# Optimization experiments

Measured on AMD Instinct MI355X. Metric: run time of the kernel, lower is better.

Reference implementation:

```python
"""Hybrid decoder layer: parallel DSA-style indexer-selected sparse attention and
FoX-style forgetting attention over the same RMS-normalised input, merged by
per-channel sigmoid gates (Griffin-style) and one output projection, then a
SwiGLU FFN and a gated per-layer input embedding, then a final RMSNorm.

Inputs:  x (BATCH, SEQ, D_MODEL) f32, p (DEPTH, BATCH, SEQ, 256) f32,
         positions (BATCH, SEQ) int32, per-layer parameters stacked on DEPTH.
Output:  (BATCH, SEQ, D_MODEL).
"""
import jax
import jax.numpy as jnp
from jax import lax
import numpy as np

D_MODEL = 2048
BATCH = 2
SEQ = 4096
DEPTH = 1

HEAD_DIM = 128
HA = 8
HA_KV = 2
H_IDX = 16
D_IDX = 64
TOPK_MAX = 256
HB = 8
ROPE_THETA = 500000.0
ROT_A = HEAD_DIM // 4
ROT_IDX = D_IDX // 4
Q_BLOCK = 128
D_FF = -(-8 * D_MODEL // (3 * 256)) * 256
D_PLE = 256
EPS = 1e-6
NEG_INF = float('-inf')

SPLIT_SIZES = (
    HA * HEAD_DIM,
    HA_KV * HEAD_DIM,
    HA_KV * HEAD_DIM,
    H_IDX * D_IDX,
    D_IDX,
    H_IDX,
    HB * HEAD_DIM,
    HB * HEAD_DIM,
    HB * HEAD_DIM,
    HB,
    D_MODEL,
    D_MODEL,
)
N_IN = sum(SPLIT_SIZES)


def rmsnorm(x, g):
    xf = x.astype(jnp.float32)
    xf = xf * lax.rsqrt(jnp.mean(xf * xf, axis=-1, keepdims=True) + EPS)
    return (xf * g.astype(jnp.float32)).astype(x.dtype)


def partial_rope(x, pos, rot):
    half = rot // 2
    inv_freq = ROPE_THETA ** (-jnp.arange(half, dtype=jnp.float32) / half)
    ang = pos.astype(jnp.float32)[:, :, None] * inv_freq
    cos = jnp.cos(ang)[:, :, None, :]
    sin = jnp.sin(ang)[:, :, None, :]
    x1 = x[..., :half].astype(jnp.float32)
    x2 = x[..., half:rot].astype(jnp.float32)
    rotated = jnp.concatenate([x1 * cos - x2 * sin, x2 * cos + x1 * sin], axis=-1).astype(x.dtype)
    return jnp.concatenate([rotated, x[..., rot:]], axis=-1)


def to_blocks(a):
    b, t = a.shape[:2]
    return jnp.moveaxis(a.reshape(b, t // Q_BLOCK, Q_BLOCK, *a.shape[2:]), 1, 0)


def from_blocks(a):
    a = jnp.moveaxis(a, 0, 1)
    return a.reshape(a.shape[0], a.shape[1] * a.shape[2], *a.shape[3:])


def dsa_sparse_attention(q, k, v, q_idx, k_idx, w_idx, top_k):
    t_len = q.shape[1]
    group = HA // HA_KV
    scale = HEAD_DIM ** -0.5
    key_pos = jnp.arange(t_len)
    t_blocks = key_pos.reshape(t_len // Q_BLOCK, Q_BLOCK)
    gather = jax.vmap(lambda table, idx: table[idx])

    def block(args):
        qb, qib, wib, tb = args
        nb = qb.shape[0]
        dots = jnp.einsum('bqhd,bsd->bqhs', qib, k_idx).astype(jnp.float32)
        score = jnp.einsum('bqh,bqhs->bqs', wib.astype(jnp.float32), jax.nn.relu(dots))
        causal = key_pos[None, :] <= tb[:, None]
        score = jnp.where(causal[None], score, NEG_INF)
        _, sel = lax.top_k(score, top_k)
        valid = sel <= tb[None, :, None]
        k_sel = gather(k, sel)
        v_sel = gather(v, sel)
        qg = qb.reshape(nb, Q_BLOCK, HA_KV, group, HEAD_DIM)
        logits = jnp.einsum('bqngd,bqsnd->bqngs', qg, k_sel).astype(jnp.float32) * scale
        logits = jnp.where(valid[:, :, None, None, :], logits, NEG_INF)
        prob = jax.nn.softmax(logits, axis=-1).astype(v.dtype)
        out = jnp.einsum('bqngs,bqsnd->bqngd', prob, v_sel)
        return out.reshape(nb, Q_BLOCK, HA * HEAD_DIM)

    out = lax.map(block, (to_blocks(q), to_blocks(q_idx), to_blocks(w_idx), t_blocks))
    return from_blocks(out)


def forgetting_attention(q, k, v, log_fcum):
    t_len = q.shape[1]
    scale = HEAD_DIM ** -0.5
    key_pos = jnp.arange(t_len)
    t_blocks = key_pos.reshape(t_len // Q_BLOCK, Q_BLOCK)
    c_keys = jnp.swapaxes(log_fcum, 1, 2)

    def block(args):
        qb, cb, tb = args
        nb = qb.shape[0]
        logits = jnp.einsum('bqhd,bshd->bhqs', qb, k).astype(jnp.float32) * scale
        logits = logits + jnp.swapaxes(cb, 1, 2)[..., None] - c_keys[:, :, None, :]
        causal = key_pos[None, :] <= tb[:, None]
        logits = jnp.where(causal[None, None], logits, NEG_INF)
        prob = jax.nn.softmax(logits, axis=-1).astype(v.dtype)
        out = jnp.einsum('bhqs,bshd->bqhd', prob, v)
        return out.reshape(nb, Q_BLOCK, HB * HEAD_DIM)

    out = lax.map(block, (to_blocks(q), to_blocks(log_fcum), t_blocks))
    return from_blocks(out)


def setup_inputs(seed: int = 0) -> dict:
    key = jax.random.key(seed)
    ks = jax.random.split(key, 17)
    f32 = jnp.float32

    def normal(k, shape, fan_in):
        return jax.random.normal(k, shape, f32) * fan_in ** -0.5

    def gain(k, shape):
        return 1.0 + 0.05 * jax.random.normal(k, shape, f32)

    wa = HA * HEAD_DIM
    wb = HB * HEAD_DIM
    return {
        'x': jax.random.normal(ks[0], (BATCH, SEQ, D_MODEL), f32),
        'p': jax.random.normal(ks[1], (DEPTH, BATCH, SEQ, D_PLE), f32),
        'positions': jnp.broadcast_to(jnp.arange(SEQ, dtype=jnp.int32), (BATCH, SEQ)),
        'g_mix': gain(ks[2], (DEPTH, D_MODEL)),
        'w_in': normal(ks[3], (DEPTH, D_MODEL, N_IN), D_MODEL),
        'b_f': 1.0 + 0.5 * jax.random.normal(ks[4], (DEPTH, HB), f32),
        'w_o_a': normal(ks[5], (DEPTH, wa, D_MODEL), wa),
        'w_o_b': normal(ks[6], (DEPTH, wb, D_MODEL), wb),
        'w_out': normal(ks[7], (DEPTH, D_MODEL, D_MODEL), D_MODEL),
        'g_ffn': gain(ks[8], (DEPTH, D_MODEL)),
        'w_ffn_gate': normal(ks[9], (DEPTH, D_MODEL, D_FF), D_MODEL),
        'w_ffn_up': normal(ks[10], (DEPTH, D_MODEL, D_FF), D_MODEL),
        'w_ffn_down': normal(ks[11], (DEPTH, D_FF, D_MODEL), D_FF),
        'g_ple': gain(ks[12], (DEPTH, D_MODEL)),
        'w_ple_gate': normal(ks[13], (DEPTH, D_MODEL, D_MODEL), D_MODEL),
        'w_ple_proj': normal(ks[14], (DEPTH, D_PLE, D_MODEL), D_PLE),
        'g_final': gain(ks[15], (D_MODEL,)),
    }


def reference(x, p, positions, g_mix, w_in, b_f, w_o_a, w_o_b, w_out, g_ffn,
              w_ffn_gate, w_ffn_up, w_ffn_down, g_ple, w_ple_gate, w_ple_proj, g_final):
    b, t_len, _ = x.shape
    top_k = min(TOPK_MAX, t_len // 4)
    split_at = [int(s) for s in np.cumsum(SPLIT_SIZES)[:-1]]
    for i in range(DEPTH):
        h = rmsnorm(x, g_mix[i])
        proj = h @ w_in[i]
        (q_a, k_a, v_a, q_i, k_i, w_i, q_b, k_b, v_b, f_b, gate_a, gate_b) = jnp.split(proj, split_at, axis=-1)

        q_a = partial_rope(q_a.reshape(b, t_len, HA, HEAD_DIM), positions, ROT_A)
        k_a = partial_rope(k_a.reshape(b, t_len, HA_KV, HEAD_DIM), positions, ROT_A)
        v_a = v_a.reshape(b, t_len, HA_KV, HEAD_DIM)
        q_i = partial_rope(q_i.reshape(b, t_len, H_IDX, D_IDX), positions, ROT_IDX)
        k_i = partial_rope(k_i[:, :, None, :], positions, ROT_IDX)[:, :, 0, :]
        w_i = w_i * (H_IDX ** -0.5 * D_IDX ** -0.5)
        out_a = dsa_sparse_attention(q_a, k_a, v_a, q_i, k_i, w_i, top_k)

        log_f = jax.nn.log_sigmoid(f_b.astype(jnp.float32) + b_f[i].astype(jnp.float32))
        log_fcum = jnp.cumsum(log_f, axis=1)
        out_b = forgetting_attention(q_b.reshape(b, t_len, HB, HEAD_DIM),
                                     k_b.reshape(b, t_len, HB, HEAD_DIM),
                                     v_b.reshape(b, t_len, HB, HEAD_DIM), log_fcum)

        y_a = out_a @ w_o_a[i]
        y_b = out_b @ w_o_b[i]
        mixed = jax.nn.sigmoid(gate_a) * y_a + jax.nn.sigmoid(gate_b) * y_b
        x = x + mixed @ w_out[i]

        h = rmsnorm(x, g_ffn[i])
        x = x + (jax.nn.silu(h @ w_ffn_gate[i]) * (h @ w_ffn_up[i])) @ w_ffn_down[i]

        h = rmsnorm(x, g_ple[i])
        x = x + jax.nn.sigmoid(h @ w_ple_gate[i]) * (p[i] @ w_ple_proj[i])
    return rmsnorm(x, g_final)
```

## Files before the change

kernel.hip:

```cpp
#include <hip/hip_runtime.h>
#include <hip/hip_cooperative_groups.h>
#include <stdint.h>
#include <cstdio>

#define LAS __attribute__((address_space(3)))
typedef _Float16 h16;
typedef _Float16 h16x8 __attribute__((ext_vector_type(8)));
typedef _Float16 h16x4 __attribute__((ext_vector_type(4)));
typedef _Float16 h16x2 __attribute__((ext_vector_type(2)));
typedef float f32x4 __attribute__((ext_vector_type(4)));
typedef float f32x2 __attribute__((ext_vector_type(2)));
typedef unsigned u32x4 __attribute__((ext_vector_type(4)));
typedef unsigned u32x2 __attribute__((ext_vector_type(2)));
typedef unsigned long long u64;
__device__ __forceinline__ int lane_id() { int r; asm volatile("v_mbcnt_lo_u32_b32 %0, -1, 0\n\tv_mbcnt_hi_u32_b32 %0, -1, %0" : "=v"(r)); return r; }

constexpr int NBATCH = 2, T = 4096, MTOK = NBATCH * T, DM = 2048;
constexpr int HA = 8, HAKV = 2, HIDX = 16, DIDX = 64, HB = 8, HD = 128;
constexpr int N_IN = 9816, N_INP = 9984, DFF = 5632, DPLE = 256, TOPK = 256;
constexpr float EPS = 1e-6f;
constexpr float ATT_SCALE = 0.08838834764831845f;

constexpr size_t MiB = 1u << 20;
constexpr size_t WS_CTL = 0;
constexpr size_t WS_RS = 512 * 1024;
constexpr size_t WS_ROPE = 1 * MiB;
constexpr size_t WS_CB = 3 * MiB;
constexpr size_t WS_LOGF = 3 * MiB + 512 * 1024;
constexpr size_t WS_MASK = 4 * MiB;
constexpr size_t WS_WIN = 8 * MiB;
constexpr size_t WS_OUTA = 8 * MiB, WS_OUTB = 24 * MiB, WS_P16 = 40 * MiB;
constexpr size_t WS_WOA = 47 * MiB, WS_WOB = 51 * MiB, WS_WOUT = 55 * MiB, WS_WGU = 63 * MiB, WS_WDN = 107 * MiB, WS_WPG = 129 * MiB, WS_WPP = 137 * MiB;
constexpr size_t WS_QA = 138 * MiB, WS_KA = 154 * MiB, WS_VA = 158 * MiB, WS_QI = 162 * MiB, WS_KI = 178 * MiB, WS_WI = 179 * MiB;
constexpr size_t WS_QB = 180 * MiB, WS_KB = 196 * MiB, WS_VB = 212 * MiB, WS_SIGA = 228 * MiB, WS_SIGB = 260 * MiB, WS_NBQ = 292 * MiB, WS_END = 296 * MiB;
constexpr size_t WS_MIXED = WS_QB;
constexpr size_t WS_H2 = WS_QA;
constexpr size_t WS_ACT = WS_QB;
constexpr size_t WS_PP = WS_QB;

namespace pg8 {
constexpr int BM = 256, BK = 64, HALF = 128, HTB = HALF * BK * 2, STAGE_BYTES = 8 * HTB, NXCD = 8, WGM = 4;
__host__ __device__ __forceinline__ int lds_byte(int r, int c) { const int st = (r >> 4) * 2 + (c >> 5), rr = r & 15, cc = c & 31, ob = rr * 64 + cc * 2; return st * 1024 + (ob ^ (((ob >> 9) & 1) << 5)); }
__host__ __device__ __forceinline__ int perm32(int rho) { const int n = rho >> 4, i = rho & 15; return 8 * (i >> 2) + 4 * n + (i & 3); }
__host__ __device__ __forceinline__ void stage_rc(int b, int& R, int& C) { const int st = b / 1024, sb = b % 1024, swz = sb ^ (((sb >> 9) & 1) << 5); R = (st >> 1) * 16 + swz / 64; C = (st & 1) * 32 + (swz % 64) / 2; }
struct Unit { int pm, pn; };
struct Gemm { const h16* A; const h16* Bt; int M, N, K; };
struct StaticOrder {
    int nM, nN, nwg, G, c;
    __host__ __device__ void init(int M, int N, int G_, int c_) { nM = M / BM; nN = N / BM; nwg = nM * nN; G = G_; c = c_; }
    __host__ __device__ bool next(int i, Unit& u) const {
        const long L = (long)i * G + c; if (L >= nwg) return false;
        int wgid = (int)L; { const int q = nwg / NXCD, r = nwg % NXCD, xcd = wgid % NXCD, off = wgid / NXCD; wgid = (xcd < r ? xcd * (q + 1) : r * (q + 1) + (xcd - r) * q) + off; }
        const int nig = WGM * nN, gid = wgid / nig, fm = gid * WGM, gsz = (nM - fm) < WGM ? (nM - fm) : WGM;
// ... 153 lines not shown
                                const size_t off = is_q ? WS_QI + ((size_t)row * 1024 + ((pn - 6) * 4 + 2 * bj + (wc >> 1)) * 64) * 2 : WS_KI + ((size_t)row * 64) * 2;
                                h16* dst = (h16*)(ws + off);
                                if ((wc & 1) == 0) {
                                    f32x4 pr;
#pragma unroll
                                    for (int j = 0; j < 4; ++j) pr[j] = __shfl_xor(v0[j], 32);
                                    const f32x4 c = *(const f32x4*)(rp + 32 + 4 * (fq & 1)), s = *(const f32x4*)(rp + 40 + 4 * (fq & 1));
                                    v0 = (fq < 2) ? (v0 * c - pr * s) : (v0 * c + pr * s);
                                }
                                st4h(dst + dd, v0); st4h(dst + dd + 16, v1);
                            } else if (wc == 2) {
                                *(f32x4*)((float*)(ws + WS_WI) + (size_t)row * 16 + 4 * fq) = v0 * 0.03125f;
                                if (fq < 2) { const f32x4 bf = *(const f32x4*)(b_f + 4 * fq); f32x4 o;
#pragma unroll
                                    for (int j = 0; j < 4; ++j) o[j] = logsigmoidf_(v1[j] + bf[j]);
                                    *(f32x4*)((float*)(ws + WS_LOGF) + (size_t)row * 8 + 4 * fq) = o; }
                            }
                        }
                    } else if (pn < 23) {
                        const int q = pn - 11, which = q >> 2, head = (q & 3) * 2 + bj;
                        h16* dst = (h16*)(ws + WS_QB + (size_t)which * (WS_KB - WS_QB)) + ((size_t)(b * HB + head) * T + t) * HD;
                        st8h(dst + d8, v0, v1);
                    } else {
                        const int q = pn - 23; const int col = (q & 7) * 256 + 128 * bj + d8;
                        h16* base = (h16*)(ws + WS_SIGA + (size_t)(q >> 3) * (WS_SIGB - WS_SIGA));
#pragma unroll
                        for (int j = 0; j < 4; ++j) { v0[j] = sigmoidf_(v0[j]); v1[j] = sigmoidf_(v1[j]); }
                        st8h(base + (size_t)row * DM + col, v0, v1);
                    }
                }
            }
// ... 517 lines not shown
}
template <int VB>
__device__ __forceinline__ void pv_tile(f32x16* o, int vb0, s16x8 pa0, s16x8 pa1, s16x8 pa2, s16x8 pa3) {
#define TRRD(dst, off) asm volatile("ds_read_b64_tr_b16 %0, %1 offset:%2" : "=&v"(dst) : "v"(vb0), "i"(off) : "memory")
#define PV_D0(d0) do { s16x4 l0, l1, l2, l3, h0, h1, h2, h3; constexpr int b_ = VB * SHM_V + v_rd_off(d0, 0, 0); \
        TRRD(l0, b_); TRRD(h0, b_ + 2048); TRRD(l1, b_ + 4096); TRRD(h1, b_ + 6144); TRRD(l2, b_ + 8192); TRRD(h2, b_ + 10240); TRRD(l3, b_ + 12288); TRRD(h3, b_ + 14336); \
        asm volatile("s_waitcnt lgkmcnt(0)" ::: "memory"); SBAR();   \
        o[d0] = mfma16(pa0, (s16x8){l0[0], l0[1], l0[2], l0[3], h0[0], h0[1], h0[2], h0[3]}, o[d0]);   \
        o[d0] = mfma16(pa1, (s16x8){l1[0], l1[1], l1[2], l1[3], h1[0], h1[1], h1[2], h1[3]}, o[d0]);   \
        o[d0] = mfma16(pa2, (s16x8){l2[0], l2[1], l2[2], l2[3], h2[0], h2[1], h2[2], h2[3]}, o[d0]);   \
        o[d0] = mfma16(pa3, (s16x8){l3[0], l3[1], l3[2], l3[3], h3[0], h3[1], h3[2], h3[3]}, o[d0]); } while (0)
    PV_D0(0); PV_D0(1); PV_D0(2); PV_D0(3);
#undef PV_D0
#undef TRRD
}
struct BlockRef { const char* Q; const char* K; const char* V; char* O; int P0; const char* NBQ; const char* MK; };
struct Seam { s16x8 qr[8]; s16x8 st_v0, st_v1, st_k0, st_k1; };
#define LD16(base, off) (*reinterpret_cast<const s16x8*>((base) + (off)))
#define VMW() asm volatile("s_waitcnt vmcnt(0)" ::: "memory")
#define VMWN(n) asm volatile("s_waitcnt vmcnt(%0)" :: "i"(n) : "memory")
#define SLOAD_H(Kp, Vp, k0) do { const char* vb_ = (Vp) + (size_t)(k0) * (D * 2); const char* kb_ = (Kp) + (size_t)(k0) * (D * 2); \
        S.st_v0 = LD16(vb_, st_off); S.st_v1 = LD16(vb_ + 32 * D * 2, st_off); S.st_k0 = LD16(kb_, st_off); S.st_k1 = LD16(kb_ + 32 * D * 2, st_off); } while (0)
#define SWRITE_HK(bf) do { *(s16x8*)(K_lds + (bf) * SHM_K + kws) = S.st_k0; *(s16x8*)(K_lds + (bf) * SHM_K + kws + 32 * 256) = S.st_k1; } while (0)
#define SWRITE_HV(bf) do { *(s16x8*)(V_lds + (bf) * SHM_V + vst0) = S.st_v0; *(s16x8*)(V_lds + (bf) * SHM_V + vst1) = S.st_v1; } while (0)
#define SWRITE_H(bf) do { SWRITE_HV(bf); SWRITE_HK(bf); } while (0)
__device__ __forceinline__ void prime(const BlockRef& cur, char* lds, Seam& S, int wv) {
    int tid = wv * 64 + lane_id(); asm volatile("" : "+v"(tid));
    const int wid = __builtin_amdgcn_readfirstlane(tid >> 6), lane = tid & 63, r32 = lane & 31, hi = lane >> 5;
    const int sr = tid >> 4, sc = (tid & 15) * 8, kws = KSWZ(sr, sc * 2); char* K_lds = lds + 2 * SHM_V;
    const unsigned st_off = (unsigned)(sr * D + sc) * 2u, q_off = (unsigned)((wid * QBLK + r32) * D + hi * 8) * 2u;
#pragma unroll
    for (int d0 = 0; d0 < 8; ++d0) S.qr[d0] = LD16(cur.Q + d0 * 32, q_off);
    SLOAD_H(cur.K, cur.V, 0); VMW(); SWRITE_HK(0);
    __syncthreads();
}
template <bool MIXB>
__device__ __forceinline__ void block(const BlockRef& cur, const BlockRef& nxt, char* lds, Seam& S, int wv) {
    int tid = wv * 64 + lane_id(); asm volatile("" : "+v"(tid));
    const int wid = __builtin_amdgcn_readfirstlane(tid >> 6), lane = tid & 63, r32 = lane & 31, hi = lane >> 5;
    const int NT = cur.P0 / KVBLK + 4;
    const int qlo = cur.P0 + wid * QBLK, qm = qlo + r32 - 4 * hi;
    char* V_lds = lds; char* K_lds = lds + 2 * SHM_V;
    float* wsf = (float*)(lds + 2 * SHM_V + 2 * SHM_K) + wid * 64; float* li_l = wsf, * al_l = wsf + 32;
    float m_reg = -1e30f, l_reg = 0; f32x16 o[4] = {};
    const int sr = tid >> 4, sc = (tid & 15) * 8, vst0 = v_st(sr, sc), vst1 = v_st(32 + sr, sc), kws = KSWZ(sr, sc * 2);
    const int vb0 = (int)(uintptr_t)V_lds + v_rd_base(lane);
    const unsigned st_off = (unsigned)(sr * D + sc) * 2u, q_off = (unsigned)((wid * QBLK + r32) * D + hi * 8) * 2u;
    const unsigned nb_off = (unsigned)hi * 16u, mk_off = (unsigned)(wid * QBLK + r32) * 512u;
    const char* Kh = cur.K; const char* Vh = cur.V;
    const char* bias_l = lds + LDS_NEED;
    if (MIXB) { const float nbref = *(const float*)(cur.NBQ + (size_t)(cur.P0 + QB - 1) * 4);
        for (int i = tid; i < cur.P0 + QB; i += NW * 64) ((float*)bias_l)[i] = ((const float*)cur.NBQ)[i] - nbref;
        __syncthreads(); }
#define RESC(a) do { if (__any((a) < 1.f)) { if (hi == 0) al_l[r32] = (a); asm volatile("s_waitcnt lgkmcnt(0)" ::: "memory");              \
                     for (int d_ = 0; d_ < 4; ++d_) for (int r = 0; r < 16; ++r) o[d_][r] *= al_l[crow(r, hi)]; } } while (0)
#define KBASE(t) ((t) * KVBLK)
#define MKW(t) (*(const u64*)(cur.MK + (size_t)(t) * 8 + mk_off))
#define PINIT(P0_, P1_, t, MW_) do { if (MIXB) { const char* nb_ = bias_l + KBASE(t) * 4 + nb_off; _Pragma("unroll") for (int g_ = 0; g_ < 4; ++g_) { \
            const f32x4 b0_ = *(const f32x4*)(nb_ + 32 * g_), b1_ = *(const f32x4*)(nb_ + 128 + 32 * g_); \
            _Pragma("unroll") for (int j_ = 0; j_ < 4; ++j_) { P0_[4 * g_ + j_] = b0_[j_]; P1_[4 * g_ + j_] = b1_[j_]; } } } else { const u64 w_ = (MW_); const unsigned lo_ = (unsigned)w_ >> (4 * hi), up_ = (unsigned)(w_ >> 32) >> (4 * hi); \
            _Pragma("unroll") for (int r_ = 0; r_ < 16; ++r_) { const int c_ = (r_ & 3) + 8 * (r_ >> 2); \
                P0_[r_] = __uint_as_float((((lo_ >> c_) & 1u) - 1u) & 0xff800000u); P1_[r_] = __uint_as_float((((up_ >> c_) & 1u) - 1u) & 0xff800000u); } } } while (0)
#define MASKT(P0_, P1_, t, MW_) do { if (MIXB) { const int kb_ = KBASE(t); if (kb_ + KVBLK - 1 > qlo) mask_causal(P0_, P1_, qm - kb_); } } while (0)
    f32x16 pA0, pA1, pB0, pB1; float mnA, mnB, alA, alB; s16x8 pa0, pa1, pa2, pa3;
    u64 mwA = 0, mwB = 0;
    if (!MIXB) { mwA = MKW(0); if (NT > 1) mwB = MKW(1); }
    PINIT(pA0, pA1, 0, mwA); if (!MIXB) { if (NT > 2) mwA = MKW(2); }
    if (NT > 1) { PINIT(pB0, pB1, 1, mwB); if (!MIXB) { if (NT > 3) mwB = MKW(3); } }
    SWRITE_HV(0); SBAR();
    if (NT > 1) SLOAD_H(Kh, Vh, KBASE(1));
    SBAR(); qkt<0>(pA0, pA1, K_lds, r32, hi, S.qr);
    MASKT(pA0, pA1, 0, mwA);
    partialSM(pA0, pA1, m_reg, mnA, alA);
    if (NT > 1) { VMW(); SWRITE_H(1); }
    __syncthreads();
#define HALF_STEP(PX0, PX1, mnX, alX, MWX, PY0, PY1, alY, MWY, t, KB, VB, SB) do {                                               \
        SBAR(); qkt<KB>(PX0, PX1, K_lds, r32, hi, S.qr);                                                                      \
        finishSM(PY0, PY1, alY, l_reg, pa0, pa1, pa2, pa3); SBAR();                                                           \
        if ((t) + 1 < NT) { PINIT(PY0, PY1, (t) + 1, MWY); if (!MIXB) { if ((t) + 3 < NT) MWY = MKW((t) + 3); } SLOAD_H(Kh, Vh, KBASE((t) + 1)); SBAR(); }                             \
        pv_tile<VB>(o, vb0, pa0, pa1, pa2, pa3); MASKT(PX0, PX1, (t), MWX); \
        partialSM(PX0, PX1, m_reg, mnX, alX);                                                                                 \
        __syncthreads();                                                                                                      \
        if ((t) + 1 < NT) { VMW(); SWRITE_H(SB); }                                                                            \
        RESC(alX); __syncthreads(); } while (0)
    for (int t = 1; t + 1 < NT; t += 2) {
        HALF_STEP(pB0, pB1, mnB, alB, mwB, pA0, pA1, alA, mwA, t, 1, 0, 0);
        HALF_STEP(pA0, pA1, mnA, alA, mwA, pB0, pB1, alB, mwB, t + 1, 0, 1, 1);
    }
    const bool even = (NT & 1) == 0;
    if (even) { SBAR(); qkt<1>(pB0, pB1, K_lds, r32, hi, S.qr); SBAR(); }
    SLOAD_H(nxt.K, nxt.V, 0); SBAR();
#pragma unroll
    for (int d0 = 0; d0 < 8; ++d0) S.qr[d0] = LD16(nxt.Q + d0 * 32, q_off);
    SBAR();
    finishSM(pA0, pA1, alA, l_reg, pa0, pa1, pa2, pa3); SBAR();
    pv_tile<0>(o, vb0, pa0, pa1, pa2, pa3);
    if (even) { MASKT(pB0, pB1, NT - 1, mwB); partialSM(pB0, pB1, m_reg, mnB, alB); __syncthreads(); RESC(alB);
        finishSM(pB0, pB1, alB, l_reg, pa0, pa1, pa2, pa3); SBAR(); pv_tile<1>(o, vb0, pa0, pa1, pa2, pa3); }
    SBAR(); VMWN(8); SWRITE_HK(0); SBAR();
    if (hi == 0) li_l[r32] = l_reg; asm volatile("s_waitcnt lgkmcnt(0)" ::: "memory");
    float rli[16];
#pragma unroll
    for (int r = 0; r < 16; ++r) rli[r] = __builtin_amdgcn_rcpf(li_l[crow(r, hi)]);
    const unsigned o_off = (unsigned)((wid * QBLK + 4 * hi) * 1024 + r32) * 2u;
#pragma unroll
    for (int r = 0; r < 16; ++r) {
#pragma unroll
        for (int d0 = 0; d0 < 4; ++d0) { const float v = o[d0][r] * rli[r];
            const float vn = __shfl_xor(v, 1);
            if ((r32 & 1) == 0) *(unsigned*)(cur.O + (size_t)(((r & 3) + 8 * (r >> 2)) * 2048 + d0 * 64) + o_off) = cvtpk(v, vn); } }
    __syncthreads();
#undef RESC
#undef KBASE
#undef PINIT
#undef MKW
#undef MASKT
#undef HALF_STEP
}
#undef LD16
#undef VMW
#undef VMWN
#undef SLOAD_H
#undef SWRITE_HK
#undef SWRITE_HV
#undef SWRITE_H
__device__ __forceinline__ BlockRef make_ref(bool mixb, unsigned char* ws, int bh, int qb) {
    const int b = bh >> 3, h = bh & 7, kvh = mixb ? bh : (b * HAKV + (h >> 2));
    BlockRef r;
    r.Q = (const char*)ws + (mixb ? WS_QB : WS_QA) + ((size_t)bh * T + (size_t)qb * QB) * D * 2;
    r.K = (const char*)ws + (mixb ? WS_KB : WS_KA) + (size_t)kvh * T * D * 2;
    r.V = (const char*)ws + (mixb ? WS_VB : WS_VA) + (size_t)kvh * T * D * 2;
    r.O = (char*)ws + (mixb ? WS_OUTB : WS_OUTA) + ((size_t)(b * T + qb * QB) * 1024 + h * D) * 2;
    r.P0 = qb * QB;
    r.NBQ = (const char*)ws + WS_CB + (size_t)bh * T * 4;
    r.MK = (const char*)ws + WS_MASK + (size_t)(b * T + qb * QB) * 64 * 8;
    return r;
}
template <bool MIXB>
__device__ __forceinline__ void run_item(int item, unsigned char* ws, char* lds, int wv) {
    const int bh = (item >> 3) & 15, x = item & 7;
    Seam S;
    BlockRef cur = make_ref(MIXB, ws, bh, x);
    prime(cur, lds, S, wv);
#pragma unroll 1
    for (int pass = 0; pass < 2; ++pass) {
        const BlockRef nxt = make_ref(MIXB, ws, bh, 15 - x);
        block<MIXB>(cur, nxt, lds, S, wv);
        cur = nxt;
    }
}
}


#define XB_TMO      128
#define XB_XCNT(j)  (256  + 64 * (j))
#define XB_XSUB(j)  (1280 + 64 * (j))
#define XB_XGEN(j)  (2304 + 64 * (j))
#define XB_TOP      3328
#define XB_TOPGEN   3392
#define XCD_BAR_WORDS 3456
#define XB_SPIN_CAP (1u << 24)
__device__ __forceinline__ unsigned xb_ld(unsigned* p)              { return __hip_atomic_load(p, __ATOMIC_RELAXED, __HIP_MEMORY_SCOPE_AGENT); }
__device__ __forceinline__ unsigned xb_add(unsigned* p, unsigned v) { return __hip_atomic_fetch_add(p, v, __ATOMIC_RELAXED, __HIP_MEMORY_SCOPE_AGENT); }
__device__ __forceinline__ unsigned xb_xcc_id() { return (unsigned)__builtin_amdgcn_s_getreg((3 << 11) | 20) & 0xFu; }
// ... 41 lines not shown
        } else {
            XB_SPIN(xb_ld(&bar[XB_XGEN(b.x)]) == gen, bar);
            __builtin_amdgcn_fence(__ATOMIC_ACQUIRE, "agent");
            asm volatile("s_waitcnt vmcnt(0)" ::: "memory");
        }
    }
    __syncthreads();
}

namespace cg = cooperative_groups;
#ifndef PROBE_DUP
#define PROBE_DUP 0
#endif
#define REP(k) for (int rep_ = 0; rep_ < (((PROBE_DUP) >> (k)) & 1) + 1; ++rep_)
constexpr int LDS_BYTES = pg8::STAGE_BYTES + 256;
constexpr int CW_QUEUE = 2048;
constexpr int CW_PANEL = 8192;
constexpr int CW_BAR = 4096;
struct Params { const float* in[17]; float* out; unsigned char* ws; };
template <class Epi>
__device__ __forceinline__ void run_gemm(LAS unsigned char* lds, const h16* A, const h16* Bt, int M, int N, int K, const Epi& e, int wv) {
    pg8::Gemm g{A, Bt, M, N, K}; pg8::StaticOrder S; S.init(M, N, (int)gridDim.x, (int)blockIdx.x);
    pg8::gemm_phase<Epi>(lds, g, S, e, wv);
}
__global__ void __launch_bounds__(512, 2) mega_fwd(Params P) {
    extern __shared__ __attribute__((aligned(16))) unsigned char lds_raw[];
    LAS unsigned char* lds = (LAS unsigned char*)lds_raw;
    const int wv = __builtin_amdgcn_readfirstlane(threadIdx.x >> 6);
    volatile LAS unsigned* bst = (volatile LAS unsigned*)(lds + pg8::STAGE_BYTES);
    if (wv == 0 && lane_id() < 2) bst[lane_id()] = 0u;
    __syncthreads();
    const XcdBarrier xbar = xcd_barrier_post((unsigned*)(P.ws + WS_CTL) + CW_BAR, bst, wv);
#define GRID_BAR() xcd_barrier(xbar, wv)
// ... 7 lines not shown
    float* RS = (float*)(ws + WS_RS); float* ROPE = (float*)(ws + WS_ROPE); float* CB = (float*)(ws + WS_CB); float* LOGF = (float*)(ws + WS_LOGF); u64* MASK = (u64*)(ws + WS_MASK);
    h16* WIN = (h16*)(ws + WS_WIN); h16* WOA = (h16*)(ws + WS_WOA); h16* WOB = (h16*)(ws + WS_WOB); h16* WOUT = (h16*)(ws + WS_WOUT);
    h16* WGU = (h16*)(ws + WS_WGU); h16* WDN = (h16*)(ws + WS_WDN); h16* WPG = (h16*)(ws + WS_WPG); h16* WPP = (h16*)(ws + WS_WPP);
    h16* QI = (h16*)(ws + WS_QI); h16* KI = (h16*)(ws + WS_KI); float* WI = (float*)(ws + WS_WI);
    h16* SIGA = (h16*)(ws + WS_SIGA); h16* SIGB = (h16*)(ws + WS_SIGB);
    h16* OUTA = (h16*)(ws + WS_OUTA); h16* OUTB = (h16*)(ws + WS_OUTB); h16* P16 = (h16*)(ws + WS_P16);
    h16* X3H = (h16*)(ws + WS_SIGA);
    h16* MIXED = (h16*)(ws + WS_MIXED); h16* H2 = (h16*)(ws + WS_H2); h16* ACT = (h16*)(ws + WS_ACT); h16* PP = (h16*)(ws + WS_PP);
    h16* H1 = (h16*)P.out;

    REP(0) { IDS(); LAS float* scr = (LAS float*)(lds + wave * 8448);
      ph_transpose<1>(w_in, nullptr, nullptr, DM, N_IN, WIN, N_INP, scr, gw, NGW, lane);
      ph_transpose<2>(w_g, w_u, g_ffn, DM, DFF, WGU, 2 * DFF, scr, gw, NGW, lane);
      ph_rope(pos, ROPE, blockIdx.x * 512 + tid, gridDim.x * 512);
      for (int i = blockIdx.x * 512 + tid; i < 3 * MTOK; i += gridDim.x * 512) RS[i] = 0.f;
      ph_rmsnorm<false>(x, g_mix, H1, nullptr, gw, NGW, lane);
    }
    GRID_BAR();
    REP(1) { EpiInProj e{ws, b_f}; run_gemm(lds, H1, WIN, MTOK, N_INP, DM, e, wv); }
    { const int fi = ((MTOK / 256) * (N_INP / 256)) % (int)gridDim.x;
    if ((int)blockIdx.x >= fi) { IDS(); (void)tid; (void)gw; (void)NGW; LAS float* scr = (LAS float*)(lds + wave * 8448); const int qw = ((int)blockIdx.x - fi) * 8 + wave, nq = ((int)gridDim.x - fi) * 8;
      ph_transpose<0>(w_o_a, nullptr, nullptr, 1024, DM, WOA, DM, scr, qw, nq, lane);
      ph_transpose<0>(w_o_b, nullptr, nullptr, 1024, DM, WOB, DM, scr, qw, nq, lane);
      ph_transpose<0>(w_out, nullptr, nullptr, DM, DM, WOUT, DM, scr, qw, nq, lane); } }
    GRID_BAR();
    REP(2) { IDS();
      if (gw >= NGW - 16) ph_cumsum(LOGF, CB, NGW - 1 - gw, lane);
      for (int it = blockIdx.x; it < 256; it += gridDim.x) { const int bb = it & 1, gi = it >> 1;
#pragma unroll 1
          for (int pass = 0; pass < 2; ++pass) idx::run_group(ws, (char*)lds_raw, (unsigned*)out + (size_t)blockIdx.x * 16 * T, bb, pass ? 255 - gi : gi, wv); }
      for (int i = blockIdx.x * 512 + tid; i < MTOK * DPLE / 4; i += gridDim.x * 512) st4h(P16 + 4 * (size_t)i, *((const f32x4*)p + i));
    }
    GRID_BAR();
    REP(3) for (int it = blockIdx.x; it < 256; it += gridDim.x) {
        const int item = (it & 7) * 32 + (it >> 3);
        if (item < 128) att::run_item<false>(item, ws, (char*)lds_raw, wv); else att::run_item<true>(item, ws, (char*)lds_raw, wv);
    }
    GRID_BAR();
    REP(4) { { EpiGate<true> e{SIGA, MIXED}; run_gemm(lds, OUTA, WOA, MTOK, DM, 1024, e, wv); }
    { EpiGate<false> e{SIGB, MIXED}; run_gemm(lds, OUTB, WOB, MTOK, DM, 1024, e, wv); } }
    GRID_BAR();
    REP(5) { EpiResidNorm<true> e{x, H2, RS}; run_gemm(lds, MIXED, WOUT, MTOK, DM, DM, e, wv); }
    GRID_BAR();
    REP(6) { EpiSwiGLU e{ACT, RS}; run_gemm(lds, H2, WGU, MTOK, 2 * DFF, DM, e, wv); }
    { const int fi = ((MTOK / 256) * (2 * DFF / 256)) % (int)gridDim.x;
    if ((int)blockIdx.x >= fi) { IDS(); (void)tid; (void)gw; (void)NGW; LAS float* scr = (LAS float*)(lds + wave * 8448); const int qw = ((int)blockIdx.x - fi) * 8 + wave, nq = ((int)gridDim.x - fi) * 8;
      ph_transpose<0>(w_d, nullptr, nullptr, DFF, DM, WDN, DM, scr, qw, nq, lane);
      ph_transpose<0>(w_pg, nullptr, g_ple, DM, DM, WPG, DM, scr, qw, nq, lane);
      ph_transpose<0>(w_pp, nullptr, nullptr, DPLE, DM, WPP, DM, scr, qw, nq, lane); } }
    GRID_BAR();
    { EpiResidNorm<false> e{nullptr, H2, RS + MTOK}; run_gemm(lds, ACT, WDN, MTOK, DM, DFF, e, wv); }
    GRID_BAR();
// ... 34 lines not shown
```

Measured before the change: 1.451 ms.

## Rebalance attention with static split-KV schedule and norm-bounded forgetting-key skipping

Replaces the fixed two-blocks-per-CU attention mapping with a precomputed 256-entry schedule. Long causal blocks are split into producer/consumer halves that exchange partial m/l/O through workspace and an atomic flag. The forgetting-attention cumsum moves into the attention block as an in-LDS scan. It also computes per-block max Q and K norms and skips leading KV tiles whose decay bias bounds their score below exp(-40). This should cut load imbalance and wasted tiles, but adds spin-wait synchronisation and an approximation that drops keys with negligible but nonzero weight.

```diff
diff --git a/kernel.hip b/kernel.hip
--- a/kernel.hip
+++ b/kernel.hip
@@ -24,6 +24,7 @@
 constexpr size_t MiB = 1u << 20;
 constexpr size_t WS_CTL = 0;
 constexpr size_t WS_RS = 512 * 1024;
+constexpr size_t WS_NORM = 640 * 1024;
 constexpr size_t WS_ROPE = 1 * MiB;
 constexpr size_t WS_CB = 3 * MiB;
 constexpr size_t WS_LOGF = 3 * MiB + 512 * 1024;
@@ -32,11 +33,15 @@
 constexpr size_t WS_OUTA = 8 * MiB, WS_OUTB = 24 * MiB, WS_P16 = 40 * MiB;
 constexpr size_t WS_WOA = 47 * MiB, WS_WOB = 51 * MiB, WS_WOUT = 55 * MiB, WS_WGU = 63 * MiB, WS_WDN = 107 * MiB, WS_WPG = 129 * MiB, WS_WPP = 137 * MiB;
 constexpr size_t WS_QA = 138 * MiB, WS_KA = 154 * MiB, WS_VA = 158 * MiB, WS_QI = 162 * MiB, WS_KI = 178 * MiB, WS_WI = 179 * MiB;
-constexpr size_t WS_QB = 180 * MiB, WS_KB = 196 * MiB, WS_VB = 212 * MiB, WS_SIGA = 228 * MiB, WS_SIGB = 260 * MiB, WS_NBQ = 292 * MiB, WS_END = 296 * MiB;
+constexpr size_t WS_QB = 180 * MiB, WS_KB = 196 * MiB, WS_VB = 212 * MiB, WS_SIGA = 228 * MiB, WS_SIGB = 260 * MiB, WS_PART = 292 * MiB, WS_END = 328 * MiB;
 constexpr size_t WS_MIXED = WS_QB;
 constexpr size_t WS_H2 = WS_QA;
 constexpr size_t WS_ACT = WS_QB;
 constexpr size_t WS_PP = WS_QB;
+constexpr int CW_QUEUE = 2048;
+constexpr int CW_SPLIT = 12288;
+constexpr int CW_PANEL = 8192;
+constexpr int CW_BAR = 4096;
 
 namespace pg8 {
 constexpr int BM = 256, BK = 64, HALF = 128, HTB = HALF * BK * 2, STAGE_BYTES = 8 * HTB, NXCD = 8, WGM = 4;
@@ -220,7 +225,9 @@
                                 if (fq < 2) { const f32x4 bf = *(const f32x4*)(b_f + 4 * fq); f32x4 o;
 #pragma unroll
                                     for (int j = 0; j < 4; ++j) o[j] = logsigmoidf_(v1[j] + bf[j]);
-                                    *(f32x4*)((float*)(ws + WS_LOGF) + (size_t)row * 8 + 4 * fq) = o; }
+                                    float* lf = (float*)(ws + WS_LOGF) + ((size_t)(b * HB + 4 * fq)) * T + t;
+#pragma unroll
+                                    for (int j = 0; j < 4; ++j) lf[(size_t)j * T] = o[j]; }
                             }
                         }
                     } else if (pn < 23) {
@@ -768,31 +775,32 @@
 #undef PV_D0
 #undef TRRD
 }
-struct BlockRef { const char* Q; const char* K; const char* V; char* O; int P0; const char* NBQ; const char* MK; };
-struct Seam { s16x8 qr[8]; s16x8 st_v0, st_v1, st_k0, st_k1; };
+struct BlockRef { const char* Q; const char* K; const char* V; char* O; int P0; const char* NBQ; const char* MK;
+                  int j0, nt;
+                  int part;
+                  char* PART; unsigned* flag; };
+struct Seam { s16x8 qr[8]; };
 #define LD16(base, off) (*reinterpret_cast<const s16x8*>((base) + (off)))
 #define VMW() asm volatile("s_waitcnt vmcnt(0)" ::: "memory")
 #define VMWN(n) asm volatile("s_waitcnt vmcnt(%0)" :: "i"(n) : "memory")
 #define SLOAD_H(Kp, Vp, k0) do { const char* vb_ = (Vp) + (size_t)(k0) * (D * 2); const char* kb_ = (Kp) + (size_t)(k0) * (D * 2); \
-        S.st_v0 = LD16(vb_, st_off); S.st_v1 = LD16(vb_ + 32 * D * 2, st_off); S.st_k0 = LD16(kb_, st_off); S.st_k1 = LD16(kb_ + 32 * D * 2, st_off); } while (0)
-#define SWRITE_HK(bf) do { *(s16x8*)(K_lds + (bf) * SHM_K + kws) = S.st_k0; *(s16x8*)(K_lds + (bf) * SHM_K + kws + 32 * 256) = S.st_k1; } while (0)
-#define SWRITE_HV(bf) do { *(s16x8*)(V_lds + (bf) * SHM_V + vst0) = S.st_v0; *(s16x8*)(V_lds + (bf) * SHM_V + vst1) = S.st_v1; } while (0)
+        st_v0 = LD16(vb_, st_off); st_v1 = LD16(vb_ + 32 * D * 2, st_off); st_k0 = LD16(kb_, st_off); st_k1 = LD16(kb_ + 32 * D * 2, st_off); } while (0)
+#define SWRITE_HK(bf) do { *(s16x8*)(K_lds + (bf) * SHM_K + kws) = st_k0; *(s16x8*)(K_lds + (bf) * SHM_K + kws + 32 * 256) = st_k1; } while (0)
+#define SWRITE_HV(bf) do { *(s16x8*)(V_lds + (bf) * SHM_V + vst0) = st_v0; *(s16x8*)(V_lds + (bf) * SHM_V + vst1) = st_v1; } while (0)
 #define SWRITE_H(bf) do { SWRITE_HV(bf); SWRITE_HK(bf); } while (0)
 __device__ __forceinline__ void prime(const BlockRef& cur, char* lds, Seam& S, int wv) {
     int tid = wv * 64 + lane_id(); asm volatile("" : "+v"(tid));
     const int wid = __builtin_amdgcn_readfirstlane(tid >> 6), lane = tid & 63, r32 = lane & 31, hi = lane >> 5;
-    const int sr = tid >> 4, sc = (tid & 15) * 8, kws = KSWZ(sr, sc * 2); char* K_lds = lds + 2 * SHM_V;
-    const unsigned st_off = (unsigned)(sr * D + sc) * 2u, q_off = (unsigned)((wid * QBLK + r32) * D + hi * 8) * 2u;
+    const unsigned q_off = (unsigned)((wid * QBLK + r32) * D + hi * 8) * 2u;
 #pragma unroll
     for (int d0 = 0; d0 < 8; ++d0) S.qr[d0] = LD16(cur.Q + d0 * 32, q_off);
-    SLOAD_H(cur.K, cur.V, 0); VMW(); SWRITE_HK(0);
-    __syncthreads();
-}
-template <bool MIXB>
+}
+template <bool MIXB, int ROLE>
 __device__ __forceinline__ void block(const BlockRef& cur, const BlockRef& nxt, char* lds, Seam& S, int wv) {
+    constexpr bool CONS = ROLE == 2;
     int tid = wv * 64 + lane_id(); asm volatile("" : "+v"(tid));
     const int wid = __builtin_amdgcn_readfirstlane(tid >> 6), lane = tid & 63, r32 = lane & 31, hi = lane >> 5;
-    const int NT = cur.P0 / KVBLK + 4;
+    int NT = cur.nt, J0 = cur.j0;
     const int qlo = cur.P0 + wid * QBLK, qm = qlo + r32 - 4 * hi;
     char* V_lds = lds; char* K_lds = lds + 2 * SHM_V;
     float* wsf = (float*)(lds + 2 * SHM_V + 2 * SHM_K) + wid * 64; float* li_l = wsf, * al_l = wsf + 32;
@@ -803,13 +811,40 @@
     const unsigned nb_off = (unsigned)hi * 16u, mk_off = (unsigned)(wid * QBLK + r32) * 512u;
     const char* Kh = cur.K; const char* Vh = cur.V;
     const char* bias_l = lds + LDS_NEED;
-    if (MIXB) { const float nbref = *(const float*)(cur.NBQ + (size_t)(cur.P0 + QB - 1) * 4);
-        for (int i = tid; i < cur.P0 + QB; i += NW * 64) ((float*)bias_l)[i] = ((const float*)cur.NBQ)[i] - nbref;
+    if (MIXB) {
+        float* cs = (float*)bias_l; float* wtot = (float*)(lds + LDS_NEED + 16384);
+        const int L = cur.P0 + QB; const float* lf = (const float*)cur.NBQ;
+        float v[8];
+        if (8 * tid < L) { const f32x4 a = *(const f32x4*)(lf + 8 * tid), b4 = *(const f32x4*)(lf + 8 * tid + 4); v[0] = a[0]; v[1] = a[1]; v[2] = a[2]; v[3] = a[3]; v[4] = b4[0]; v[5] = b4[1]; v[6] = b4[2]; v[7] = b4[3]; }
+        else {
+#pragma unroll
+            for (int i = 0; i < 8; ++i) v[i] = 0.f; }
+#pragma unroll
+        for (int i = 1; i < 8; ++i) v[i] += v[i - 1];
+        float inc = v[7];
+#pragma unroll
+        for (int o_ = 1; o_ < 64; o_ <<= 1) { const float nb = __shfl_up(inc, o_); if (lane >= o_) inc += nb; }
+        if (lane == 63) wtot[wid] = inc;
+        __syncthreads();
+        float base = inc - v[7];
+#pragma unroll
+        for (int w_ = 0; w_ < 7; ++w_) base += (w_ < wid) ? wtot[w_] : 0.f;
+        if (8 * tid < L) {
+#pragma unroll
+            for (int i = 0; i < 8; ++i) cs[8 * tid + i] = (base + v[i]) * -11.313708498984761f; }
+        __syncthreads();
+        { const float qk2 = __int_as_float(cur.j0);
+          const int s_ = 64 * lane + 63; const float dc = (s_ < cur.P0) ? (cs[s_] - cs[cur.P0]) * SCALE : 0.f;
+          const bool keep = (s_ >= cur.P0) || (qk2 + dc >= -40.0f);
+          J0 = __builtin_ctzll(__ballot(keep)); NT = cur.P0 / KVBLK + 4 - J0; }
+        const float nbref = cs[L - 1];
+        __syncthreads();
+        for (int i = J0 * KVBLK + tid; i < L; i += NW * 64) cs[i] -= nbref;
         __syncthreads(); }
 #define RESC(a) do { if (__any((a) < 1.f)) { if (hi == 0) al_l[r32] = (a); asm volatile("s_waitcnt lgkmcnt(0)" ::: "memory");              \
                      for (int d_ = 0; d_ < 4; ++d_) for (int r = 0; r < 16; ++r) o[d_][r] *= al_l[crow(r, hi)]; } } while (0)
-#define KBASE(t) ((t) * KVBLK)
-#define MKW(t) (*(const u64*)(cur.MK + (size_t)(t) * 8 + mk_off))
+#define KBASE(t) ((J0 + (t)) * KVBLK)
+#define MKW(t) (*(const u64*)(cur.MK + (size_t)(J0 + (t)) * 8 + mk_off))
 #define PINIT(P0_, P1_, t, MW_) do { if (MIXB) { const char* nb_ = bias_l + KBASE(t) * 4 + nb_off; _Pragma("unroll") for (int g_ = 0; g_ < 4; ++g_) { \
             const f32x4 b0_ = *(const f32x4*)(nb_ + 32 * g_), b1_ = *(const f32x4*)(nb_ + 128 + 32 * g_); \
             _Pragma("unroll") for (int j_ = 0; j_ < 4; ++j_) { P0_[4 * g_ + j_] = b0_[j_]; P1_[4 * g_ + j_] = b1_[j_]; } } } else { const u64 w_ = (MW_); const unsigned lo_ = (unsigned)w_ >> (4 * hi), up_ = (unsigned)(w_ >> 32) >> (4 * hi); \
@@ -821,7 +856,9 @@
     if (!MIXB) { mwA = MKW(0); if (NT > 1) mwB = MKW(1); }
     PINIT(pA0, pA1, 0, mwA); if (!MIXB) { if (NT > 2) mwA = MKW(2); }
     if (NT > 1) { PINIT(pB0, pB1, 1, mwB); if (!MIXB) { if (NT > 3) mwB = MKW(3); } }
-    SWRITE_HV(0); SBAR();
+    s16x8 st_v0, st_v1, st_k0, st_k1;
+    SLOAD_H(Kh, Vh, KBASE(0)); VMW(); SWRITE_HK(0); SWRITE_HV(0); SBAR();
+    __syncthreads();
     if (NT > 1) SLOAD_H(Kh, Vh, KBASE(1));
     SBAR(); qkt<0>(pA0, pA1, K_lds, r32, hi, S.qr);
     MASKT(pA0, pA1, 0, mwA);
@@ -843,26 +880,56 @@
     }
     const bool even = (NT & 1) == 0;
     if (even) { SBAR(); qkt<1>(pB0, pB1, K_lds, r32, hi, S.qr); SBAR(); }
-    SLOAD_H(nxt.K, nxt.V, 0); SBAR();
-#pragma unroll
-    for (int d0 = 0; d0 < 8; ++d0) S.qr[d0] = LD16(nxt.Q + d0 * 32, q_off);
+    if (!CONS) {
+#pragma unroll
+        for (int d0 = 0; d0 < 8; ++d0) S.qr[d0] = LD16(nxt.Q + d0 * 32, q_off); }
     SBAR();
     finishSM(pA0, pA1, alA, l_reg, pa0, pa1, pa2, pa3); SBAR();
     pv_tile<0>(o, vb0, pa0, pa1, pa2, pa3);
     if (even) { MASKT(pB0, pB1, NT - 1, mwB); partialSM(pB0, pB1, m_reg, mnB, alB); __syncthreads(); RESC(alB);
         finishSM(pB0, pB1, alB, l_reg, pa0, pa1, pa2, pa3); SBAR(); pv_tile<1>(o, vb0, pa0, pa1, pa2, pa3); }
-    SBAR(); VMWN(8); SWRITE_HK(0); SBAR();
-    if (hi == 0) li_l[r32] = l_reg; asm volatile("s_waitcnt lgkmcnt(0)" ::: "memory");
-    float rli[16];
-#pragma unroll
-    for (int r = 0; r < 16; ++r) rli[r] = __builtin_amdgcn_rcpf(li_l[crow(r, hi)]);
-    const unsigned o_off = (unsigned)((wid * QBLK + 4 * hi) * 1024 + r32) * 2u;
-#pragma unroll
-    for (int r = 0; r < 16; ++r) {
-#pragma unroll
-        for (int d0 = 0; d0 < 4; ++d0) { const float v = o[d0][r] * rli[r];
-            const float vn = __shfl_xor(v, 1);
-            if ((r32 & 1) == 0) *(unsigned*)(cur.O + (size_t)(((r & 3) + 8 * (r >> 2)) * 2048 + d0 * 64) + o_off) = cvtpk(v, vn); } }
+    constexpr float C2E = 1.4426950408889634f * SCALE;
+    if (!CONS && cur.part == 1) {
+        float* po = (float*)cur.PART + (size_t)wid * (64 * 64) + lane;
+#pragma unroll
+        for (int d0 = 0; d0 < 4; ++d0)
+#pragma unroll
+            for (int r = 0; r < 16; ++r) po[(d0 * 16 + r) * 64] = o[d0][r];
+        float* pml = (float*)cur.PART + 8 * 64 * 64 + wid * 128;
+        pml[lane] = m_reg; pml[64 + lane] = l_reg;
+        asm volatile("s_waitcnt vmcnt(0)" ::: "memory");
+        __syncthreads();
+        if (tid == 0) { __builtin_amdgcn_fence(__ATOMIC_RELEASE, "agent"); asm volatile("s_waitcnt vmcnt(0)" ::: "memory"); __hip_atomic_store(cur.flag, 1u, __ATOMIC_RELAXED, __HIP_MEMORY_SCOPE_AGENT); }
+    } else {
+        float a_me = 1.f;
+        if (CONS) {
+            if (tid == 0) { unsigned spins = 0; while (__hip_atomic_load(cur.flag, __ATOMIC_RELAXED, __HIP_MEMORY_SCOPE_AGENT) == 0u) { __builtin_amdgcn_s_sleep(4); if (++spins > (1u << 22)) break; }
+                __builtin_amdgcn_fence(__ATOMIC_ACQUIRE, "agent"); asm volatile("s_waitcnt vmcnt(0)" ::: "memory"); }
+            __syncthreads();
+            const float* pml = (const float*)cur.PART + 8 * 64 * 64 + wid * 128;
+            const float m2 = pml[lane], l2 = pml[64 + lane];
+            const float mm = fmaxf(m_reg, m2); a_me = __builtin_amdgcn_exp2f((m_reg - mm) * C2E); const float a_ot = __builtin_amdgcn_exp2f((m2 - mm) * C2E);
+            l_reg = l_reg * a_me + l2 * a_ot;
+            if (hi == 0) { li_l[r32] = a_me; al_l[r32] = a_ot; } asm volatile("s_waitcnt lgkmcnt(0)" ::: "memory");
+            const float* po = (const float*)cur.PART + (size_t)wid * (64 * 64) + lane;
+#pragma unroll
+            for (int r = 0; r < 16; ++r) { const float fa = li_l[crow(r, hi)], fb = al_l[crow(r, hi)];
+#pragma unroll
+                for (int d0 = 0; d0 < 4; ++d0) o[d0][r] = o[d0][r] * fa + po[(d0 * 16 + r) * 64] * fb; }
+            asm volatile("s_waitcnt lgkmcnt(0)" ::: "memory");
+        }
+        if (hi == 0) li_l[r32] = l_reg; asm volatile("s_waitcnt lgkmcnt(0)" ::: "memory");
+        float rli[16];
+#pragma unroll
+        for (int r = 0; r < 16; ++r) rli[r] = __builtin_amdgcn_rcpf(li_l[crow(r, hi)]);
+        const unsigned o_off = (unsigned)((wid * QBLK + 4 * hi) * 1024 + r32) * 2u;
+#pragma unroll
+        for (int r = 0; r < 16; ++r) {
+#pragma unroll
+            for (int d0 = 0; d0 < 4; ++d0) { const float v = o[d0][r] * rli[r];
+                const float vn = __shfl_xor(v, 1);
+                if ((r32 & 1) == 0) *(unsigned*)(cur.O + (size_t)(((r & 3) + 8 * (r >> 2)) * 2048 + d0 * 64) + o_off) = cvtpk(v, vn); } }
+    }
     __syncthreads();
 #undef RESC
 #undef KBASE
@@ -878,7 +945,268 @@
 #undef SWRITE_HK
 #undef SWRITE_HV
 #undef SWRITE_H
-__device__ __forceinline__ BlockRef make_ref(bool mixb, unsigned char* ws, int bh, int qb) {
+constexpr int SCHED_MAXI = 3;
+__device__ const short SCHED[256][3] = {
+  {6752, 242, -1},
+  {6768, 498, -1},
+  {6784, 754, -1},
+  {6800, 1010, -1},
+  {6816, 1266, -1},
+  {6832, 1522, -1},
+  {6848, 1778, -1},
+  {6864, 2034, -1},
+  {6880, 2290, -1},
+  {6896, 2546, -1},
+  {6944, 2802, -1},
+  {6960, 3058, -1},
+  {6976, 3314, -1},
+  {6992, 3570, -1},
+  {7008, 3826, -1},
+  {7024, 4082, -1},
+  {5856, 226, -1},
+  {5872, 482, -1},
+  {5920, 738, -1},
+  {5936, 994, -1},
+  {5952, 1250, -1},
+  {5968, 1506, -1},
+  {5984, 1762, -1},
+  {6000, 2018, -1},
+  {6016, 2274, -1},
+  {6032, 2530, -1},
+  {6048, 2786, -1},
+  {6064, 3042, -1},
+  {6080, 3298, -1},
+  {6096, 3554, -1},
+  {6112, 3810, -1},
+  {6128, 4066, -1},
+  {2064, 5280, 210},
+  {5296, 6160, 466},
+  {2320, 5312, 722},
+  {5328, 6416, 978},
+  {2576, 5344, 1234},
+  {5360, 6672, 1490},
+  {2832, 5408, 1746},
+  {5424, 6928, 2002},
+  {3088, 5440, 2258},
+  {5456, 7184, 2514},
+  {3344, 5472, 2770},
+  {5488, 7440, 3026},
+  {3600, 5504, 3282},
+  {5520, 7696, 3538},
+  {3856, 5536, 3794},
+  {5552, 7952, 4050},
+  {4416, 7328, 194},
+  {4432, 7344, 450},
+  {4448, 7360, 706},
+  {4464, 7376, 962},
+  {4480, 7392, 1218},
+  {4496, 7408, 1474},
+  {4512, 7456, 1730},
+  {4528, 7472, 1986},
+  {4544, 7488, 2242},
+  {4560, 7504, 2498},
+  {4576, 7520, 2754},
+  {4592, 7536, 3010},
+  {4640, 7552, 3266},
+  {4656, 7568, 3522},
+  {4672, 7584, 3778},
+  {4688, 7600, 4034},
+  {32, 7616, 178},
+  {288, 7632, 434},
+  {544, 7648, 690},
+  {800, 7664, 946},
+  {1056, 7712, 1202},
+  {1312, 7728, 1458},
+  {1568, 7744, 1714},
+  {1824, 7760, 1970},
+  {2080, 7776, 2226},
+  {2336, 7792, 2482},
+  {2592, 7808, 2738},
+  {2848, 7824, 2994},
+  {3104, 7840, 3250},
+  {3360, 7856, 3506},
+  {3616, 7872, 3762},
+  {3872, 7888, 4018},
+  {2112, 162, -1},
+  {2193, 418, -1},
+  {2368, 674, -1},
+  {2449, 930, -1},
+  {2624, 1186, -1},
+  {2705, 1442, -1},
+  {2880, 1698, -1},
+  {2961, 1954, -1},
+  {3136, 2210, -1},
+  {3217, 2466, -1},
+  {3392, 2722, -1},
+  {3473, 2978, -1},
+  {3648, 3234, -1},
+  {3729, 3490, -1},
+  {3904, 3746, -1},
+  {3985, 4002, -1},
+  {64, 146, -1},
+  {145, 402, -1},
+  {320, 658, -1},
+  {401, 914, -1},
+  {576, 1170, -1},
+  {657, 1426, -1},
+  {832, 1682, -1},
+  {913, 1938, -1},
+  {1088, 2194, -1},
+  {1169, 2450, -1},
+  {1344, 2706, -1},
+  {1425, 2962, -1},
+  {1600, 3218, -1},
+  {1681, 3474, -1},
+  {1856, 3730, -1},
+  {1937, 3986, -1},
+  {161, 130, -1},
+  {417, 386, -1},
+  {673, 642, -1},
+  {929, 898, -1},
+  {1185, 1154, -1},
+  {1441, 1410, -1},
+  {1697, 1666, -1},
+  {1953, 1922, -1},
+  {2209, 2178, -1},
+  {2465, 2434, -1},
+  {2721, 2690, -1},
+  {2977, 2946, -1},
+  {3233, 3202, -1},
+  {3489, 3458, -1},
+  {3745, 3714, -1},
+  {4001, 3970, -1},
+  {112, 6176, -1},
+  {241, 6192, -1},
+  {368, 6208, -1},
+  {497, 6224, -1},
+  {624, 6240, -1},
+  {753, 6256, -1},
+  {880, 6272, -1},
+  {1009, 6288, -1},
+  {1136, 6304, -1},
+  {1265, 6320, -1},
+  {1392, 6336, -1},
+  {1521, 6352, -1},
+  {1648, 6368, -1},
+  {1777, 6384, -1},
+  {1904, 6432, -1},
+  {2033, 6448, -1},
+  {2160, 6464, -1},
+  {2289, 6480, -1},
+  {2416, 6496, -1},
+  {2545, 6512, -1},
+  {2672, 6528, -1},
+  {2801, 6544, -1},
+  {2928, 6560, -1},
+  {3057, 6576, -1},
+  {3184, 6592, -1},
+  {3313, 6608, -1},
+  {3440, 6624, -1},
+  {3569, 6640, -1},
+  {3696, 6688, -1},
+  {3825, 6704, -1},
+  {3952, 6720, -1},
+  {4081, 6736, -1},
+  {225, 0, 5568},
+  {481, 5584, 4096},
+  {737, 256, 5600},
+  {993, 5616, 4352},
+  {1249, 512, 5664},
+  {1505, 5680, 4608},
+  {1761, 768, 5696},
+  {2017, 5712, 4864},
+  {2273, 1024, 5728},
+  {2529, 5744, 5120},
+  {2785, 1280, 5760},
+  {3041, 5776, 5376},
+  {3297, 1536, 5792},
+  {3553, 5808, 5632},
+  {3809, 1792, 5824},
+  {4065, 5840, 5888},
+  {96, 4704, 7904},
+  {209, 4720, 7920},
+  {352, 4736, 7968},
+  {465, 4752, 7984},
+  {608, 4768, 8000},
+  {721, 4784, 8016},
+  {864, 4800, 8032},
+  {977, 4816, 8048},
+  {1120, 4832, 8064},
+  {1233, 4848, 8080},
+  {1376, 4896, 8096},
+  {1489, 4912, 8112},
+  {1632, 4928, 8128},
+  {1745, 4944, 8144},
+  {1888, 4960, 8160},
+  {2001, 4976, 8176},
+  {2144, 16, 4992},
+  {2257, 5008, 4112},
+  {2400, 272, 5024},
+  {2513, 5040, 4368},
+  {2656, 528, 5056},
+  {2769, 5072, 4624},
+  {2912, 784, 5088},
+  {3025, 5104, 4880},
+  {3168, 1040, 5152},
+  {3281, 5168, 5136},
+  {3424, 1296, 5184},
+  {3537, 5200, 5392},
+  {3680, 1552, 5216},
+  {3793, 5232, 5648},
+  {3936, 1808, 5248},
+  {4049, 5264, 5904},
+  {193, 4128, 7040},
+  {449, 4144, 7056},
+  {705, 4160, 7072},
+  {961, 4176, 7088},
+  {1217, 4192, 7104},
+  {1473, 4208, 7120},
+  {1729, 4224, 7136},
+  {1985, 4240, 7152},
+  {2241, 4256, 7200},
+  {2497, 4272, 7216},
+  {2753, 4288, 7232},
+  {3009, 4304, 7248},
+  {3265, 4320, 7264},
+  {3521, 4336, 7280},
+  {3777, 4384, 7296},
+  {4033, 4400, 7312},
+  {129, 80, -1},
+  {177, 385, -1},
+  {641, 336, -1},
+  {433, 897, -1},
+  {1153, 592, -1},
+  {689, 1409, -1},
+  {1665, 848, -1},
+  {945, 1921, -1},
+  {2177, 1104, -1},
+  {1201, 2433, -1},
+  {2689, 1360, -1},
+  {1457, 2945, -1},
+  {3201, 1616, -1},
+  {1713, 3457, -1},
+  {3713, 1872, -1},
+  {1969, 3969, -1},
+  {2128, 48, 2048},
+  {2225, 304, 6144},
+  {2384, 560, 2304},
+  {2481, 816, 6400},
+  {2640, 1072, 2560},
+  {2737, 1328, 6656},
+  {2896, 1584, 2816},
+  {2993, 1840, 6912},
+  {3152, 2096, 3072},
+  {3249, 2352, 7168},
+  {3408, 2608, 3328},
+  {3505, 2864, 7424},
+  {3664, 3120, 3584},
+  {3761, 3376, 7680},
+  {3920, 3632, 3840},
+  {4017, 3888, 7936},
+};
+
+__device__ __forceinline__ BlockRef make_ref(int code, unsigned char* ws) {
+    const bool mixb = (code >> 12) != 0; const int bh = (code >> 8) & 15, qb = (code >> 4) & 15, part = code & 15;
     const int b = bh >> 3, h = bh & 7, kvh = mixb ? bh : (b * HAKV + (h >> 2));
     BlockRef r;
     r.Q = (const char*)ws + (mixb ? WS_QB : WS_QA) + ((size_t)bh * T + (size_t)qb * QB) * D * 2;
@@ -888,20 +1216,35 @@
     r.P0 = qb * QB;
     r.NBQ = (const char*)ws + WS_CB + (size_t)bh * T * 4;
     r.MK = (const char*)ws + WS_MASK + (size_t)(b * T + qb * QB) * 64 * 8;
+    const int NTall = r.P0 / KVBLK + 4;
+    r.part = part; r.j0 = 0; r.nt = NTall;
+    r.PART = (char*)ws + WS_PART + (size_t)(bh * 8 + (qb & 7)) * 135168; r.flag = (unsigned*)(ws + WS_CTL) + CW_SPLIT + (bh * 8 + (qb & 7));
+    if (part == 1) r.nt = NTall / 2; else if (part == 2) { r.j0 = NTall / 2; r.nt = NTall - NTall / 2; }
+    if (mixb) {
+        const unsigned* nrm = (const unsigned*)(ws + WS_NORM);
+        const float q2 = __uint_as_float(nrm[bh * 16 + qb]), k2 = __uint_as_float(nrm[256 + bh]);
+        const float qk = 2.0f * __builtin_sqrtf(q2 * k2) * SCALE;
+        r.j0 = __float_as_int(qk);
+        r.NBQ = (const char*)ws + WS_LOGF + (size_t)bh * T * 4;
+    }
     return r;
 }
-template <bool MIXB>
-__device__ __forceinline__ void run_item(int item, unsigned char* ws, char* lds, int wv) {
-    const int bh = (item >> 3) & 15, x = item & 7;
+__device__ __forceinline__ void run_list(int cu, unsigned char* ws, char* lds, int wv) {
     Seam S;
-    BlockRef cur = make_ref(MIXB, ws, bh, x);
+    int code = SCHED[cu][0];
+    if (code < 0) return;
+    BlockRef cur = make_ref(code, ws);
     prime(cur, lds, S, wv);
 #pragma unroll 1
-    for (int pass = 0; pass < 2; ++pass) {
-        const BlockRef nxt = make_ref(MIXB, ws, bh, 15 - x);
-        block<MIXB>(cur, nxt, lds, S, wv);
-        cur = nxt;
-    }
+    for (int k = 0; k < SCHED_MAXI; ++k) {
+        if ((code & 15) == 2) break;
+        const int ncode = (k + 1 < SCHED_MAXI) ? SCHED[cu][k + 1] : -1;
+        const BlockRef nxt = ncode >= 0 ? make_ref(ncode, ws) : cur;
+        if ((code >> 12) != 0) block<true, 0>(cur, nxt, lds, S, wv); else block<false, 0>(cur, nxt, lds, S, wv);
+        if (ncode < 0) return;
+        cur = nxt; code = ncode;
+    }
+    block<false, 2>(cur, cur, lds, S, wv);
 }
 }
 
@@ -973,9 +1316,6 @@
 #endif
 #define REP(k) for (int rep_ = 0; rep_ < (((PROBE_DUP) >> (k)) & 1) + 1; ++rep_)
 constexpr int LDS_BYTES = pg8::STAGE_BYTES + 256;
-constexpr int CW_QUEUE = 2048;
-constexpr int CW_PANEL = 8192;
-constexpr int CW_BAR = 4096;
 struct Params { const float* in[17]; float* out; unsigned char* ws; };
 template <class Epi>
 __device__ __forceinline__ void run_gemm(LAS unsigned char* lds, const h16* A, const h16* Bt, int M, int N, int K, const Epi& e, int wv) {
@@ -1013,6 +1353,7 @@
       ph_transpose<2>(w_g, w_u, g_ffn, DM, DFF, WGU, 2 * DFF, scr, gw, NGW, lane);
       ph_rope(pos, ROPE, blockIdx.x * 512 + tid, gridDim.x * 512);
       for (int i = blockIdx.x * 512 + tid; i < 3 * MTOK; i += gridDim.x * 512) RS[i] = 0.f;
+      for (int i = blockIdx.x * 512 + tid; i < 272; i += gridDim.x * 512) ((unsigned*)(ws + WS_NORM))[i] = 0u;
       ph_rmsnorm<false>(x, g_mix, H1, nullptr, gw, NGW, lane);
     }
     GRID_BAR();
@@ -1024,17 +1365,24 @@
       ph_transpose<0>(w_out, nullptr, nullptr, DM, DM, WOUT, DM, scr, qw, nq, lane); } }
     GRID_BAR();
     REP(2) { IDS();
-      if (gw >= NGW - 16) ph_cumsum(LOGF, CB, NGW - 1 - gw, lane);
+      for (int r0 = gw * 16; r0 < 16 * T; r0 += NGW * 16) {
+          const int row = r0 + (lane >> 2); float sq = 0.f, sk = 0.f;
+          const h16x8* qp = (const h16x8*)((const h16*)(ws + WS_QB) + (size_t)row * HD + (lane & 3) * 32); const h16x8* kp = (const h16x8*)((const h16*)(ws + WS_KB) + (size_t)row * HD + (lane & 3) * 32);
+#pragma unroll
+          for (int i = 0; i < 4; ++i) { const h16x8 a = qp[i], bq = kp[i];
+#pragma unroll
+              for (int e = 0; e < 8; ++e) { sq = fmaf((float)a[e], (float)a[e], sq); sk = fmaf((float)bq[e], (float)bq[e], sk); } }
+#pragma unroll
+          for (int o = 1; o < 64; o <<= 1) { if (o < 4) { sq += __shfl_xor(sq, o); sk += __shfl_xor(sk, o); } else { sq = fmaxf(sq, __shfl_xor(sq, o)); sk = fmaxf(sk, __shfl_xor(sk, o)); } }
+          if (lane == 0) { unsigned* nrm = (unsigned*)(ws + WS_NORM); atomicMax(nrm + (r0 >> 8), __float_as_uint(sq)); atomicMax(nrm + 256 + (r0 >> 12), __float_as_uint(sk)); }
+      }
       for (int it = blockIdx.x; it < 256; it += gridDim.x) { const int bb = it & 1, gi = it >> 1;
 #pragma unroll 1
           for (int pass = 0; pass < 2; ++pass) idx::run_group(ws, (char*)lds_raw, (unsigned*)out + (size_t)blockIdx.x * 16 * T, bb, pass ? 255 - gi : gi, wv); }
       for (int i = blockIdx.x * 512 + tid; i < MTOK * DPLE / 4; i += gridDim.x * 512) st4h(P16 + 4 * (size_t)i, *((const f32x4*)p + i));
     }
     GRID_BAR();
-    REP(3) for (int it = blockIdx.x; it < 256; it += gridDim.x) {
-        const int item = (it & 7) * 32 + (it >> 3);
-        if (item < 128) att::run_item<false>(item, ws, (char*)lds_raw, wv); else att::run_item<true>(item, ws, (char*)lds_raw, wv);
-    }
+    REP(3) for (int cu = blockIdx.x; cu < 256; cu += gridDim.x) att::run_list(cu, ws, (char*)lds_raw, wv);
     GRID_BAR();
     REP(4) { { EpiGate<true> e{SIGA, MIXED}; run_gemm(lds, OUTA, WOA, MTOK, DM, 1024, e, wv); }
     { EpiGate<false> e{SIGB, MIXED}; run_gemm(lds, OUTB, WOB, MTOK, DM, 1024, e, wv); } }
```

Measured after the change: 1.432 ms. Within noise of the previous version (-1.3%).
